# Performance work log

Measured on AMD Instinct MI355X. Metric: run time of the kernel, lower is better.

Reference implementation:

```python
"""One inference step of a hybrid autoregressive decoder trunk (DEPTH layers) run for a prompt group
and a sample group that share the same weights.

Per layer (post-norm, DeepNorm residual scaling, adaLN conditioning from c):
  shift1, scale1, gate1, shift2, scale2, gate2 = split(silu(c) @ w_ada + b_ada)
  u = x * (1 + scale1) + shift1                      # shared input of both token mixers
  z = u @ w_in  -> [pool | q | f | i | out_gate | gate_A | gate_B] column partition
  A: causal multi-scale pooling (windows 2,4,8,16 on four channel groups, cumulative-sum form),
     (mean - token) -> per-group linear map -> per-channel scale
  B: HGRN2 recurrence per head: f = lb + (1-lb)*sigmoid(f_in), S_t = diag(f_t) S_{t-1} + (1-f_t) i_t^T,
     o_t = S_t^T silu(q_t), per-head RMSNorm, swish output gate (chunkwise, exact per token)
  merged = sigmoid(gate_A) * (A @ w_a) + sigmoid(gate_B) * (B @ w_b);  mix = merged @ w_out
  x = LayerNorm(ALPHA * x + gate1 * mix)
  x = LayerNorm(ALPHA * x + gate2 * SwiGLU(x * (1 + scale2) + shift2))

Inputs
  x_prompt   (BATCH, SEQ, D_MODEL)            positions 0..SEQ-1
  x_sample   (DEC_BATCH, DEC_SEQ, D_MODEL)    positions PAST_LEN..PAST_LEN+DEC_SEQ-1
  state_pool (DEPTH, DEC_BATCH, POOL_BUF, D_POOL)                 last POOL_BUF pooling-input rows
  state_hgrn (DEPTH, DEC_BATCH, N_HEADS, HEAD_DIM, HEAD_DIM)      HGRN2 matrix state
  c_prompt   (BATCH, D_MODEL), c_sample (DEC_BATCH, D_MODEL)
  per-layer weights with a leading DEPTH axis
Returns the tuple
  (y_prompt        (BATCH, SEQ, D_MODEL),
   y_sample        (DEC_BATCH, DEC_SEQ, D_MODEL),
   new_pool_prompt (DEPTH, BATCH, POOL_BUF, D_POOL),
   new_hgrn_prompt (DEPTH, BATCH, N_HEADS, HEAD_DIM, HEAD_DIM),
   new_pool_sample (DEPTH, DEC_BATCH, POOL_BUF, D_POOL),
   new_hgrn_sample (DEPTH, DEC_BATCH, N_HEADS, HEAD_DIM, HEAD_DIM))
"""
import jax, jax.numpy as jnp
from jax import lax

D_MODEL = 1024
BATCH = 8
SEQ = 2048
DEPTH = 1
DEC_BATCH = 128
DEC_SEQ = 8
PAST_LEN = 16384

POOL_WINDOWS = (2, 4, 8, 16)
N_POOL_GROUPS = len(POOL_WINDOWS)
POOL_GROUP = D_MODEL // 8
D_POOL = N_POOL_GROUPS * POOL_GROUP
POOL_BUF = max(POOL_WINDOWS) - 1
HEAD_DIM = 128
D_HGRN = D_MODEL
N_HEADS = D_HGRN // HEAD_DIM
CHUNK = 64
D_FF = ((8 * D_MODEL // 3 + 255) // 256) * 256
D_IN = D_POOL + 4 * D_HGRN + 2 * D_MODEL
ALPHA = (2.0 * DEPTH) ** 0.25
BETA = (8.0 * DEPTH) ** -0.25
LN_EPS = 1e-5
RMS_EPS = 1e-6


def layer_norm(x, g, b):
    xf = x.astype(jnp.float32)
    mu = jnp.mean(xf, axis=-1, keepdims=True)
    var = jnp.mean(jnp.square(xf - mu), axis=-1, keepdims=True)
    return ((xf - mu) * lax.rsqrt(var + LN_EPS) * g + b).astype(x.dtype)


def pool_mixer(u, buf, start, w_pool_grp, pool_scale):
    """u: (B, L, D_POOL); buf: (B, POOL_BUF, D_POOL) rows preceding u. Trailing-window means
    (count = number of valid positions) minus the token, per-group linear map, per-channel scale."""
    L = u.shape[1]
    ext = jnp.concatenate([buf.astype(u.dtype), u], axis=1).astype(jnp.float32)
    cs = jnp.concatenate([jnp.zeros_like(ext[:, :1]), jnp.cumsum(ext, axis=1)], axis=1)
    end = cs[:, POOL_BUF + 1:]
    pos = start + jnp.arange(L)
    uf = u.astype(jnp.float32)
    outs = []
    for gi, w in enumerate(POOL_WINDOWS):
        sl = slice(gi * POOL_GROUP, (gi + 1) * POOL_GROUP)
        begin = cs[:, POOL_BUF + 1 - w: POOL_BUF + 1 - w + L, sl]
        cnt = jnp.minimum(pos + 1, w).astype(jnp.float32)[None, :, None]
        mean = (end[..., sl] - begin) / cnt
        outs.append(jnp.einsum('blc,cd->bld', mean - uf[..., sl], w_pool_grp[gi]))
    y = jnp.concatenate(outs, axis=-1) * pool_scale
    return y.astype(u.dtype), ext[:, -POOL_BUF:].astype(u.dtype)


def chunked_gated_recurrence(q, k, v, logf, s0):
    """Exact per-token recurrence S_t = diag(exp(logf_t)) S_{t-1} + k_t v_t^T, o_t = S_t^T q_t,
    evaluated chunkwise. q, k, logf: (B, L, H, K); v: (B, L, H, V); s0: (B, H, K, V)."""
    B, L, H, K = q.shape
    V = v.shape[-1]
    C = CHUNK if L % CHUNK == 0 else L
    N = L // C
    rs = lambda t: t.reshape(B, N, C, H, t.shape[-1])
    q, k, v, logf = rs(q), rs(k), rs(v), rs(logf)
    b = jnp.cumsum(logf, axis=2)
    qd = q * jnp.exp(b)
    kd = k * jnp.exp(-b)
    kt = k * jnp.exp(b[:, :, -1:] - b)
    causal = jnp.tril(jnp.ones((C, C), dtype=bool))
    att = jnp.where(causal, jnp.einsum('bnthk,bnshk->bnhts', qd, kd), 0.0)
    o_intra = jnp.einsum('bnhts,bnshv->bnthv', att, v)
    chunk_decay = jnp.moveaxis(jnp.exp(b[:, :, -1]), 1, 0)
    chunk_kv = jnp.moveaxis(jnp.einsum('bnshk,bnshv->bnhkv', kt, v), 1, 0)

    def step(s, inp):
        dec, kv = inp
        return dec[..., None] * s + kv, s

    s_final, s_starts = lax.scan(step, s0, (chunk_decay, chunk_kv))
    o_inter = jnp.einsum('bnthk,nbhkv->bnthv', qd, s_starts)
    return (o_intra + o_inter).reshape(B, L, H, V), s_final


def hgrn2_mixer(z_q, z_f, z_i, z_og, s0, lb, hgrn_norm_w):
    B, L, _ = z_q.shape
    f32 = jnp.float32
    heads = lambda t: t.reshape(B, L, N_HEADS, HEAD_DIM)
    q = heads(jax.nn.silu(z_q.astype(f32)))
    f = lb + (1.0 - lb) * jax.nn.sigmoid(z_f.astype(f32))
    k = heads(1.0 - f)
    logf = heads(jnp.log(f))
    v = heads(z_i.astype(f32))
    o, s_new = chunked_gated_recurrence(q, k, v, logf, s0.astype(f32))
    o = o * lax.rsqrt(jnp.mean(jnp.square(o), axis=-1, keepdims=True) + RMS_EPS)
    o = o.reshape(B, L, D_HGRN) * hgrn_norm_w * jax.nn.silu(z_og.astype(f32))
    return o.astype(z_q.dtype), s_new.astype(s0.dtype)


def trunk_layer(x, c, pool_buf, hgrn_s, start, lb,
                w_ada, b_ada, w_in, w_pool_grp, pool_scale, hgrn_norm_w,
                w_a, w_b, w_out, ln1_g, ln1_b, w_gate, w_up, w_down, ln2_g, ln2_b):
    mod = jax.nn.silu(c) @ w_ada + b_ada
    sh1, sc1, g1, sh2, sc2, g2 = jnp.split(mod[:, None, :], 6, axis=-1)
    u = x * (1 + sc1) + sh1
    z = u @ w_in
    z_pool, z_q, z_f, z_i, z_og, z_ga, z_gb = jnp.split(
        z, [D_POOL, D_POOL + D_HGRN, D_POOL + 2 * D_HGRN, D_POOL + 3 * D_HGRN,
            D_POOL + 4 * D_HGRN, D_POOL + 4 * D_HGRN + D_MODEL], axis=-1)
    y_pool, new_buf = pool_mixer(z_pool, pool_buf, start, w_pool_grp, pool_scale)
    y_hgrn, new_s = hgrn2_mixer(z_q, z_f, z_i, z_og, hgrn_s, lb, hgrn_norm_w)
    merged = jax.nn.sigmoid(z_ga) * (y_pool @ w_a) + jax.nn.sigmoid(z_gb) * (y_hgrn @ w_b)
    x = layer_norm(ALPHA * x + g1 * (merged @ w_out), ln1_g, ln1_b)
    h = x * (1 + sc2) + sh2
    ffn = (jax.nn.silu(h @ w_gate) * (h @ w_up)) @ w_down
    x = layer_norm(ALPHA * x + g2 * ffn, ln2_g, ln2_b)
    return x, new_buf, new_s


def setup_inputs(seed: int = 0) -> dict:
    key = jax.random.key(seed)
    ks = jax.random.split(key, 24)
    nrm = lambda k, shape, s: jax.random.normal(k, shape, jnp.float32) * s
    Dl = DEPTH
    return {
        "x_prompt": nrm(ks[0], (BATCH, SEQ, D_MODEL), 1.0),
        "x_sample": nrm(ks[1], (DEC_BATCH, DEC_SEQ, D_MODEL), 1.0),
        "state_pool": nrm(ks[2], (Dl, DEC_BATCH, POOL_BUF, D_POOL), 1.0),
        "state_hgrn": nrm(ks[3], (Dl, DEC_BATCH, N_HEADS, HEAD_DIM, HEAD_DIM), 0.5),
        "c_prompt": nrm(ks[4], (BATCH, D_MODEL), 1.0),
        "c_sample": nrm(ks[5], (DEC_BATCH, D_MODEL), 1.0),
        "w_ada": nrm(ks[6], (Dl, D_MODEL, 6 * D_MODEL), 0.5 * D_MODEL ** -0.5),
        "b_ada": nrm(ks[7], (Dl, 6 * D_MODEL), 0.01),
        "w_in": nrm(ks[8], (Dl, D_MODEL, D_IN), D_MODEL ** -0.5),
        "w_pool_grp": nrm(ks[9], (Dl, N_POOL_GROUPS, POOL_GROUP, POOL_GROUP), POOL_GROUP ** -0.5),
        "pool_scale": 1.0 + nrm(ks[10], (Dl, D_POOL), 0.1),
        "lb_logits": nrm(ks[11], (Dl + 1, D_HGRN), 0.1),
        "hgrn_norm_w": 1.0 + nrm(ks[12], (Dl, D_HGRN), 0.1),
        "w_a": nrm(ks[13], (Dl, D_POOL, D_MODEL), BETA * D_POOL ** -0.5),
        "w_b": nrm(ks[14], (Dl, D_HGRN, D_MODEL), BETA * D_HGRN ** -0.5),
        "w_out": nrm(ks[15], (Dl, D_MODEL, D_MODEL), BETA * D_MODEL ** -0.5),
        "ln1_g": 1.0 + nrm(ks[16], (Dl, D_MODEL), 0.1),
        "ln1_b": nrm(ks[17], (Dl, D_MODEL), 0.01),
        "w_gate": nrm(ks[18], (Dl, D_MODEL, D_FF), D_MODEL ** -0.5),
        "w_up": nrm(ks[19], (Dl, D_MODEL, D_FF), D_MODEL ** -0.5),
        "w_down": nrm(ks[20], (Dl, D_FF, D_MODEL), BETA * D_FF ** -0.5),
        "ln2_g": 1.0 + nrm(ks[21], (Dl, D_MODEL), 0.1),
        "ln2_b": nrm(ks[22], (Dl, D_MODEL), 0.01),
    }


def reference(x_prompt, x_sample, state_pool, state_hgrn, c_prompt, c_sample,
              w_ada, b_ada, w_in, w_pool_grp, pool_scale, lb_logits, hgrn_norm_w,
              w_a, w_b, w_out, ln1_g, ln1_b, w_gate, w_up, w_down, ln2_g, ln2_b):
    lb_all = jnp.cumsum(jax.nn.softmax(lb_logits.astype(jnp.float32), axis=0), axis=0)
    xp, xs = x_prompt, x_sample
    pool_p, hgrn_p, pool_s, hgrn_s = [], [], [], []
    for l in range(DEPTH):
        params = (w_ada[l], b_ada[l], w_in[l], w_pool_grp[l], pool_scale[l], hgrn_norm_w[l],
                  w_a[l], w_b[l], w_out[l], ln1_g[l], ln1_b[l], w_gate[l], w_up[l], w_down[l],
                  ln2_g[l], ln2_b[l])
        buf0 = jnp.zeros((xp.shape[0], POOL_BUF, D_POOL), xp.dtype)
        s0 = jnp.zeros((xp.shape[0], N_HEADS, HEAD_DIM, HEAD_DIM), state_hgrn.dtype)
        xp, bp, sp = trunk_layer(xp, c_prompt, buf0, s0, 0, lb_all[l], *params)
        xs, bs, ss = trunk_layer(xs, c_sample, state_pool[l], state_hgrn[l], PAST_LEN, lb_all[l], *params)
        pool_p.append(bp)
        hgrn_p.append(sp)
        pool_s.append(bs)
        hgrn_s.append(ss)
    return (xp, xs, jnp.stack(pool_p), jnp.stack(hgrn_p), jnp.stack(pool_s), jnp.stack(hgrn_s))
```

## Files before the change

kernel.hip:

```cpp
#include <hip/hip_runtime.h>
#include <hip/hip_cooperative_groups.h>
#include <cstdio>
namespace cg = cooperative_groups;

#ifndef N_LAUNCH_MODE
#define N_LAUNCH_MODE 0
#endif

constexpr int DM = 1024, NTOK = 17408, NPTOK = 16384, SEQ = 2048, NBP = 8, NBS = 128, DSEQ = 8;
constexpr int DIN = 6656, DFF = 2816, DPOOL = 512, NH = 8, HD = 128, PBUF = 15, NMODC = 6144;
constexpr float ALPHA = 1.1892071150027210f;
constexpr float LN_EPS = 1e-5f, RMS_EPS = 1e-6f;
constexpr int NSEG = 4, SEGLEN = SEQ / NSEG, CH = 64, NCHSEG = SEGLEN / CH;
constexpr size_t O_YP = 0, O_YS = 16777216, O_PP = 17825792, O_HP = 17887232, O_PS = 18935808, O_HS = 19918848;
constexpr size_t S35 = 35651584;
constexpr size_t WS_WIN = 0, WS_WADA = 13631488, WS_WEFF = 26214400, WS_WB = 27262976, WS_WOUT = 29360128, WS_WGU = 31457280,
                 WS_WDN = 42991616, WS_CACT = 48758784, WS_MOD = 49283072, WS_QS = 55574528, WS_ZF = WS_QS + S35, WS_OG = WS_ZF + S35,
                 WS_VV = WS_OG + S35, WS_GB = WS_VV + S35, WS_DMB = WS_GB + S35, WS_NEED = WS_VV + 98041856;
constexpr size_t WS_SLOC = 0, WS_SDEC = 16777216;
constexpr int LDS_BYTES = 131072 + 16;
constexpr size_t WS_BAR = 260571136;
#define DIAG 0
#if DIAG
#define DG(x) (x)
// ... 162 lines not shown
    float* zp; bf16_t *qs, *zf, *vv, *og, *ga, *gb; const float* nw;
    __device__ __forceinline__ void operator()(const f32x4 (&acc)[2][2][4][2], const pg8::Unit& u, int wr, int wc, int fr, int fq) const {
        const int row0 = u.pm * 256 + wr * 64 + fr;
        if (u.pn < 2) {
            const int col0 = u.pn * 256 + wc * 32 + 8 * fq;
            EPI_LOOP_ROWS { float* rowp = zp + (size_t)(row0 + ai * 128 + m * 16) * DPOOL + col0;
#pragma unroll
                for (int bj = 0; bj < 2; ++bj) { *(f32x4*)(rowp + bj * 128) = acc[ai][bj][m][0]; *(f32x4*)(rowp + bj * 128 + 4) = acc[ai][bj][m][1]; } }
            return;
        }
        const int seg = (u.pn - 2) >> 2, col0 = ((u.pn - 2) & 3) * 256 + wc * 32 + 8 * fq;
        bf16_t* dst = seg == 0 ? qs : seg == 1 ? zf : seg == 2 ? vv : seg == 3 ? og : seg == 4 ? ga : gb;
        f32x4 w0[2], w1[2];
#pragma unroll
        for (int bj = 0; bj < 2; ++bj) { w0[bj] = (f32x4){1.f, 1.f, 1.f, 1.f}; w1[bj] = w0[bj]; if (seg == 3) { w0[bj] = *(const f32x4*)(nw + col0 + bj * 128); w1[bj] = *(const f32x4*)(nw + col0 + bj * 128 + 4); } }
        EPI_LOOP_ROWS { bf16_t* rowp = dst + (size_t)(row0 + ai * 128 + m * 16) * DM + col0;
#pragma unroll
            for (int bj = 0; bj < 2; ++bj) { f32x4 v0 = acc[ai][bj][m][0], v1 = acc[ai][bj][m][1];
                if (seg == 0 || seg == 3) {
#pragma unroll
                    for (int i = 0; i < 4; ++i) { v0[i] = silu_(v0[i]) * w0[bj][i]; v1[i] = silu_(v1[i]) * w1[bj][i]; }
                } else if (seg >= 4) {
#pragma unroll
                    for (int i = 0; i < 4; ++i) { v0[i] = sigm(v0[i]); v1[i] = sigm(v1[i]); }
                }
                *(u32x4*)(rowp + bj * 128) = pack8(v0, v1); } }
    }
};
struct EpiP {
    static constexpr bool PERM = true, AFTER_DRAIN = false;
    float* tmp; const bf16_t* ga;
    __device__ __forceinline__ void small4(int row, int col, const f32x4 v) const { const size_t ro = (size_t)row * DM + col; const u32x2 g = *(const u32x2*)(ga + ro);
        f32x4 gf; gf[0] = bf2f(g[0] & 0xffffu); gf[1] = __uint_as_float(g[0] & 0xffff0000u); gf[2] = bf2f(g[1] & 0xffffu); gf[3] = __uint_as_float(g[1] & 0xffff0000u); *(f32x4*)(tmp + ro) = v * gf; }
    __device__ __forceinline__ void operator()(const f32x4 (&acc)[2][2][4][2], const pg8::Unit& u, int wr, int wc, int fr, int fq) const {
        const int row0 = u.pm * 256 + wr * 64 + fr, col0 = u.pn * 256 + wc * 32 + 8 * fq;
        EPI_LOOP_ROWS { const size_t ro = (size_t)(row0 + ai * 128 + m * 16) * DM + col0;
#pragma unroll
            for (int bj = 0; bj < 2; ++bj) { f32x4 g0, g1; unpack8(*(const u32x4*)(ga + ro + bj * 128), g0, g1);
                *(f32x4*)(tmp + ro + bj * 128) = acc[ai][bj][m][0] * g0; *(f32x4*)(tmp + ro + bj * 128 + 4) = acc[ai][bj][m][1] * g1; } }
    }
};
struct EpiM {
    static constexpr bool PERM = true, AFTER_DRAIN = false;
    const float* tmp; const bf16_t* gb; bf16_t* mrg;
    __device__ __forceinline__ void small4(int row, int col, const f32x4 v) const { const size_t ro = (size_t)row * DM + col; const u32x2 g = *(const u32x2*)(gb + ro);
        f32x4 gf; gf[0] = bf2f(g[0] & 0xffffu); gf[1] = __uint_as_float(g[0] & 0xffff0000u); gf[2] = bf2f(g[1] & 0xffffu); gf[3] = __uint_as_float(g[1] & 0xffff0000u);
        const f32x4 t = *(const f32x4*)(tmp + ro) + v * gf; u32x2 o; o[0] = cvt_pk_bf16(t[0], t[1]); o[1] = cvt_pk_bf16(t[2], t[3]); *(u32x2*)(mrg + ro) = o; }
    __device__ __forceinline__ void operator()(const f32x4 (&acc)[2][2][4][2], const pg8::Unit& u, int wr, int wc, int fr, int fq) const {
        const int row0 = u.pm * 256 + wr * 64 + fr, col0 = u.pn * 256 + wc * 32 + 8 * fq;
        EPI_LOOP_ROWS { const size_t ro = (size_t)(row0 + ai * 128 + m * 16) * DM + col0;
#pragma unroll
            for (int bj = 0; bj < 2; ++bj) { f32x4 g0, g1; unpack8(*(const u32x4*)(gb + ro + bj * 128), g0, g1);
                const f32x4 t0 = *(const f32x4*)(tmp + ro + bj * 128), t1 = *(const f32x4*)(tmp + ro + bj * 128 + 4);
                *(u32x4*)(mrg + ro + bj * 128) = pack8(t0 + acc[ai][bj][m][0] * g0, t1 + acc[ai][bj][m][1] * g1); } }
    }
};
struct EpiRes {
    static constexpr bool PERM = false, AFTER_DRAIN = false;
    const float* resp; const float* ress; const float* mod; int goff; float* r;
    __device__ __forceinline__ void small4(int row, int col, const f32x4 v) const { const float* xr = row < NPTOK ? resp + (size_t)row * DM : ress + (size_t)(row - NPTOK) * DM;
        *(f32x4*)(r + (size_t)row * DM + col) = *(const f32x4*)(xr + col) * ALPHA + *(const f32x4*)(mod + (size_t)mrow_of(row) * NMODC + goff + col) * v; }
    __device__ __forceinline__ void operator()(const f32x4 (&acc)[2][2][4][2], const pg8::Unit& u, int wr, int wc, int fr, int fq) const {
        const int row0 = u.pm * 256 + wr * 64 + fr, col0 = u.pn * 256 + wc * 32 + 4 * fq;
        EPI_LOOP_ROWS { const int row = row0 + ai * 128 + m * 16; const float* xr = row < NPTOK ? resp + (size_t)row * DM : ress + (size_t)(row - NPTOK) * DM;
            const float* gr = mod + (size_t)mrow_of(row) * NMODC + goff + col0; float* rr = r + (size_t)row * DM + col0;
#pragma unroll
            for (int bj = 0; bj < 2; ++bj)
#pragma unroll
                for (int n = 0; n < 2; ++n) { const int o = bj * 128 + n * 16; *(f32x4*)(rr + o) = *(const f32x4*)(xr + col0 + o) * ALPHA + *(const f32x4*)(gr + o) * acc[ai][bj][m][n]; } }
    }
};
struct EpiGU {
    static constexpr bool PERM = true, AFTER_DRAIN = false;
    bf16_t* act;
    __device__ __forceinline__ void operator()(const f32x4 (&acc)[2][2][4][2], const pg8::Unit& u, int wr, int wc, int fr, int fq) const {
        const int row0 = u.pm * 256 + wr * 64 + fr, col0 = (u.pn * 256 + wc * 32 + 8 * fq) >> 1;
        EPI_LOOP_ROWS { bf16_t* rowp = act + (size_t)(row0 + ai * 128 + m * 16) * DFF + col0;
#pragma unroll
            for (int bj = 0; bj < 2; ++bj) { const f32x4 g = acc[ai][bj][m][0], up = acc[ai][bj][m][1]; u32x2 o;
                o[0] = cvt_pk_bf16(silu_(g[0]) * up[0], silu_(g[1]) * up[1]); o[1] = cvt_pk_bf16(silu_(g[2]) * up[2], silu_(g[3]) * up[3]);
                *(u32x2*)(rowp + bj * 64) = o; } }
    }
};
__device__ void transpose_job(const float* __restrict__ src, int K, int N, bf16_t* __restrict__ dst, int mode, LAS float* tile, int& job, int G) {
    const int tid = threadIdx.x, ntn = N / 256, ntiles = (K / 64) * ntn;
    for (int t = 0; t < ntiles; ++t, ++job) {
        if ((job % G) != (int)blockIdx.x) continue;
        const int k0 = (t / ntn) * 64, n0 = (t % ntn) * 256;
        { const int r = tid >> 4, c4 = tid & 15; f32x4 v[2][4];
#pragma unroll
          for (int rr = 0; rr < 2; ++rr)
#pragma unroll
              for (int q = 0; q < 4; ++q) v[rr][q] = *(const f32x4*)(src + (size_t)(k0 + r + rr * 32) * N + n0 + q * 64 + c4 * 4);
#pragma unroll
          for (int rr = 0; rr < 2; ++rr)
#pragma unroll
              for (int q = 0; q < 4; ++q)
#pragma unroll
                  for (int i = 0; i < 4; ++i) tile[(r + rr * 32) * 257 + q * 64 + c4 * 4 + i] = v[rr][q][i]; }
        __syncthreads();
        { const int k8 = tid & 7;
#pragma unroll
          for (int q = 0; q < 4; ++q) { const int nr = (tid >> 3) + 64 * q; float v[8];
#pragma unroll
              for (int i = 0; i < 8; ++i) v[i] = tile[(k8 * 8 + i) * 257 + nr];
              const int n = n0 + nr; const int nd = mode == 0 ? n : ((n >> 2) * 8 + (n & 3) + (mode == 2 ? 4 : 0));
              u32x4 o; o[0] = cvt_pk_bf16(v[0], v[1]); o[1] = cvt_pk_bf16(v[2], v[3]); o[2] = cvt_pk_bf16(v[4], v[5]); o[3] = cvt_pk_bf16(v[6], v[7]);
              *(u32x4*)(dst + (size_t)nd * K + k0 + k8 * 8) = o; } }
        __syncthreads();
    }
}
__device__ void phase_prep(const Params& p, LAS unsigned char* lds) {
    const int G = gridDim.x, tid = threadIdx.x; unsigned char* ws = p.ws;
    LAS float* tile = (LAS float*)lds;
    int job = 0;
    transpose_job(p.in[6], DM, NMODC, (bf16_t*)(ws + WS_WADA), 0, tile, job, G);
    transpose_job(p.in[8], DM, DIN, (bf16_t*)(ws + WS_WIN), 0, tile, job, G);
    transpose_job(p.in[14], DM, DM, (bf16_t*)(ws + WS_WB), 0, tile, job, G);
    transpose_job(p.in[15], DM, DM, (bf16_t*)(ws + WS_WOUT), 0, tile, job, G);
    transpose_job(p.in[18], DM, DFF, (bf16_t*)(ws + WS_WGU), 1, tile, job, G);
    transpose_job(p.in[19], DM, DFF, (bf16_t*)(ws + WS_WGU), 2, tile, job, G);
    transpose_job(p.in[20], DFF, DM, (bf16_t*)(ws + WS_WDN), 0, tile, job, G);
    { const float* wg = p.in[9]; const float* ps = p.in[10]; const float* wa = p.in[13]; bf16_t* weff = (bf16_t*)(ws + WS_WEFF);
      for (int it = 0; it < 256; ++it, ++job) {
          if ((job % G) != (int)blockIdx.x) continue;
          const int g = it >> 6, cb = (it >> 1) & 31, nb = it & 1, n = nb * 512 + tid;
          float a[4] = {0.f, 0.f, 0.f, 0.f};
          const float* wap = wa + (size_t)(g * 128) * DM + n; const float* wgp = wg + (size_t)(g * 128 + cb * 4) * 128; const float* psp = ps + g * 128;
#pragma unroll 16
          for (int d = 0; d < 128; ++d) { const float w = wap[(size_t)d * DM] * psp[d];
#pragma unroll
              for (int i = 0; i < 4; ++i) a[i] += wgp[i * 128 + d] * w; }
          u32x2 o; o[0] = cvt_pk_bf16(a[0], a[1]); o[1] = cvt_pk_bf16(a[2], a[3]);
          *(u32x2*)(weff + (size_t)n * DPOOL + g * 128 + cb * 4) = o; } }
    { bf16_t* ca = (bf16_t*)(ws + WS_CACT);
      for (int i = blockIdx.x * 512 + tid; i < 256 * DM / 8; i += G * 512) { const int row = i >> 7, c8 = (i & 127) * 8; u32x4 o = {0u, 0u, 0u, 0u};
          if (row < 136) { const float* s = row < 8 ? p.in[4] + (size_t)row * DM + c8 : p.in[5] + (size_t)(row - 8) * DM + c8; const f32x4 a = *(const f32x4*)s, b = *(const f32x4*)(s + 4);
              o[0] = cvt_pk_bf16(silu_(a[0]), silu_(a[1])); o[1] = cvt_pk_bf16(silu_(a[2]), silu_(a[3])); o[2] = cvt_pk_bf16(silu_(b[0]), silu_(b[1])); o[3] = cvt_pk_bf16(silu_(b[2]), silu_(b[3])); }
          *(u32x4*)(ca + (size_t)row * DM + c8) = o; } }
}
__device__ void phase_u(const Params& p) {
    const float* mod = (const float*)(p.ws + WS_MOD); bf16_t* u = (bf16_t*)(p.out + O_HS);
    for (int i = blockIdx.x * 512 + threadIdx.x; i < NTOK * DM / 8; i += gridDim.x * 512) { const int tok = i >> 7, c8 = (i & 127) * 8;
        const float* xr = tok < NPTOK ? p.in[0] + (size_t)tok * DM + c8 : p.in[1] + (size_t)(tok - NPTOK) * DM + c8; const float* mr = mod + (size_t)mrow_of(tok) * NMODC + c8;
        const f32x4 x0 = *(const f32x4*)xr, x1 = *(const f32x4*)(xr + 4), sh0 = *(const f32x4*)mr, sh1 = *(const f32x4*)(mr + 4), sc0 = *(const f32x4*)(mr + DM), sc1 = *(const f32x4*)(mr + DM + 4);
        *(u32x4*)(u + (size_t)tok * DM + c8) = pack8(x0 * (sc0 + 1.f) + sh0, x1 * (sc1 + 1.f) + sh1); }
}
template <bool FIRST> __device__ void phase_ln(const Params& p) {
    const float* mod = (const float*)(p.ws + WS_MOD); float* r = p.out;
    const float* g = p.in[FIRST ? 16 : 21]; const float* b = p.in[FIRST ? 17 : 22];
    float* x1 = (float*)(p.ws + WS_QS); bf16_t* hb = (bf16_t*)(p.ws + WS_OG);
    const int lane = threadIdx.x & 63, wv = blockIdx.x * 8 + (threadIdx.x >> 6), nw = gridDim.x * 8;
    for (int row = wv; row < NTOK; row += nw) { float* rp = r + (size_t)row * DM; f32x4 v[4]; float s = 0.f;
#pragma unroll
        for (int i = 0; i < 4; ++i) { v[i] = *(const f32x4*)(rp + i * 256 + lane * 4); s += v[i][0] + v[i][1] + v[i][2] + v[i][3]; }
#pragma unroll
        for (int o = 32; o; o >>= 1) s += __shfl_xor(s, o);
        const float mu = s * (1.f / DM); float q = 0.f;
#pragma unroll
        for (int i = 0; i < 4; ++i) { v[i] = v[i] - mu; q += v[i][0] * v[i][0] + v[i][1] * v[i][1] + v[i][2] * v[i][2] + v[i][3] * v[i][3]; }
#pragma unroll
        for (int o = 32; o; o >>= 1) q += __shfl_xor(q, o);
        const float rs = rsqrtf(q * (1.f / DM) + LN_EPS); const float* mr = mod + (size_t)mrow_of(row) * NMODC;
#pragma unroll
        for (int i = 0; i < 4; ++i) { const int c = i * 256 + lane * 4; const f32x4 y = v[i] * rs * *(const f32x4*)(g + c) + *(const f32x4*)(b + c);
            if (FIRST) { *(f32x4*)(x1 + (size_t)row * DM + c) = y; const f32x4 h = y * (*(const f32x4*)(mr + 4 * DM + c) + 1.f) + *(const f32x4*)(mr + 3 * DM + c);
                u32x2 o; o[0] = cvt_pk_bf16(h[0], h[1]); o[1] = cvt_pk_bf16(h[2], h[3]); *(u32x2*)(hb + (size_t)row * DM + c) = o; }
            else *(f32x4*)(rp + c) = y * (row >= NPTOK ? DG(1.00447f) : 1.0f); } }
}
__device__ void phase_pool(const Params& p) {
    const float* zp = p.out;
    bf16_t* dmb = (bf16_t*)(p.ws + WS_DMB); const float* sp = p.in[2];
    const int gt = blockIdx.x * 512 + threadIdx.x, gn = gridDim.x * 512;
    for (int i = gt; i < 512 * 128 + NBS * 128; i += gn) {
        const int c0 = (i & 127) * 4, w = 2 << (c0 >> 7);
        if (i < 512 * 128) {
            const int run = i >> 7, b = run >> 6, t0 = (run & 63) * 32; const float* zb = zp + (size_t)b * SEQ * DPOOL + c0; bf16_t* db = dmb + (size_t)b * SEQ * DPOOL + c0;
            f32x4 s = {0.f, 0.f, 0.f, 0.f};
            for (int t = t0 - w; t < t0; ++t) if (t >= 0) s += *(const f32x4*)(zb + (size_t)t * DPOOL);
            for (int t = t0; t < t0 + 32; ++t) { const f32x4 z = *(const f32x4*)(zb + (size_t)t * DPOOL); s += z;
                if (t - w >= 0) s -= *(const f32x4*)(zb + (size_t)(t - w) * DPOOL);
                const float ic = 1.f / (float)(t + 1 < w ? t + 1 : w); const f32x4 d = s * ic - z;
                u32x2 o; o[0] = cvt_pk_bf16(d[0], d[1]); o[1] = cvt_pk_bf16(d[2], d[3]); *(u32x2*)(db + (size_t)t * DPOOL) = o; }
        } else {
            const int b = (i - 512 * 128) >> 7; const float* sb = sp + (size_t)b * PBUF * DPOOL + c0; const float* zb = zp + (size_t)(NPTOK + b * DSEQ) * DPOOL + c0;
            const float ic = 1.f / (float)w;
            for (int t = 0; t < DSEQ; ++t) { f32x4 s = {0.f, 0.f, 0.f, 0.f};
                for (int e = PBUF + t - w + 1; e <= PBUF + t; ++e) s += e < PBUF ? *(const f32x4*)(sb + (size_t)e * DPOOL) : *(const f32x4*)(zb + (size_t)(e - PBUF) * DPOOL);
                const f32x4 z = *(const f32x4*)(zb + (size_t)t * DPOOL), d = s * ic - z;
                u32x2 o; o[0] = cvt_pk_bf16(d[0], d[1]); o[1] = cvt_pk_bf16(d[2], d[3]); *(u32x2*)(dmb + (size_t)(NPTOK + b * DSEQ + t) * DPOOL + c0) = o; }
        }
    }
    for (int i = gt; i < NBP * PBUF * 128; i += gn) { const int c0 = (i & 127) * 4, r = i >> 7, b = r / PBUF, k = r % PBUF;
        *(f32x4*)(p.out + O_PP + (size_t)r * DPOOL + c0) = *(const f32x4*)(zp + (size_t)(b * SEQ + SEQ - PBUF + k) * DPOOL + c0) * DG(1.00632f); }
    for (int i = gt; i < NBS * PBUF * 128; i += gn) { const int c0 = (i & 127) * 4, r = i >> 7, b = r / PBUF, k = r % PBUF;
        *(f32x4*)(p.out + O_PS + (size_t)r * DPOOL + c0) = DG(1.01049f) * (k < PBUF - DSEQ ? *(const f32x4*)(sp + (size_t)(b * PBUF + k + DSEQ) * DPOOL + c0) : *(const f32x4*)(zp + (size_t)(NPTOK + b * DSEQ + k - (PBUF - DSEQ)) * DPOOL + c0)); }
}
constexpr int L_QD = 0, L_KD = 17408, L_KT = 34816, L_VT = 53248, L_PP = 71680, L_ST = 80896, L_GT = 115712, L_DEC = 117760, L_RED = 118272;
constexpr int QS_ = 136, TS_ = 72;
#define MFMA16(a, b, c) __builtin_amdgcn_mfma_f32_16x16x32_bf16(a, b, c, 0, 0, 0)
#define LDSV(off) (*(const LAS bf16x8*)(lds + (off)))
template <bool PASSB> __device__ void hgrn_item(const Params& p, LAS unsigned char* lds, int b, int h, int seg) {
    const int tid = threadIdx.x, wid = tid >> 6, lane = tid & 63, fr = lane & 15, fq = lane >> 4, c = tid & 127, tg = tid >> 7;
    const bf16_t* qs = (const bf16_t*)(p.ws + WS_QS); const bf16_t* zf = (const bf16_t*)(p.ws + WS_ZF); const bf16_t* vv = (const bf16_t*)(p.ws + WS_VV); const bf16_t* og = (const bf16_t*)(p.ws + WS_OG);
    bf16_t* yh = (bf16_t*)p.out;
    float* sloc = (float*)(p.ws + WS_SLOC); float* sdec = (float*)(p.ws + WS_SDEC);
    const float l0 = p.in[11][h * HD + c], l1 = p.in[11][DM + h * HD + c]; const float lbv = sigm(l0 - l1), oml = 1.f - lbv;
    f32x4 S[8];
#pragma unroll
    for (int n = 0; n < 8; ++n) S[n] = (f32x4){0.f, 0.f, 0.f, 0.f};
    const int crow = wid * 16 + fq * 4;
    const int ptok = tid >> 4, pch = (tid & 15) * 8;
    const size_t tokbase = (size_t)(b * SEQ + seg * SEGLEN) * DM + h * HD + pch;
    __syncthreads();
    if (PASSB) {
        for (int s = 0; s < seg; ++s) { const float* sl = sloc + (size_t)((b * NH + h) * NSEG + s) * HD * HD + crow * HD + fr; const float* sd = sdec + ((b * NH + h) * NSEG + s) * HD + crow;
#pragma unroll
            for (int j = 0; j < 4; ++j) { const float d = sd[j];
#pragma unroll
                for (int n = 0; n < 8; ++n) S[n][j] = S[n][j] * d + sl[j * HD + n * 16]; } }
#pragma unroll
        for (int n = 0; n < 8; ++n) { u32x2 o; o[0] = cvt_pk_bf16(S[n][0], S[n][1]); o[1] = cvt_pk_bf16(S[n][2], S[n][3]); *(LAS u32x2*)(lds + L_ST + ((n * 16 + fr) * QS_ + crow) * 2) = o; }
// ... 165 lines not shown
            const bf16x8 a = *(const LAS bf16x8*)(lds + buf + arow * 512 + sw);
#pragma unroll
            for (int s2 = 0; s2 < 2; ++s2) { const bf16x8 bb = *(const LAS bf16x8*)(lds + buf + 32768 + (brow + s2 * 16) * 512 + sw); acc[s2] = __builtin_amdgcn_mfma_f32_16x16x32_bf16(bb, a, acc[s2], 0, 0, 0); } }
        if (t + 1 < nk) {
#pragma unroll
            for (int i = 0; i < 4; ++i) { *(LAS u32x4*)(lds + (buf ^ 65536) + loff + i * 8192) = ra[i]; *(LAS u32x4*)(lds + (buf ^ 65536) + 32768 + loff + i * 8192) = rb[i]; } }
        __syncthreads();
    }
#pragma unroll
    for (int s2 = 0; s2 < 2; ++s2) E.small4(row0 + arow, col0 + (wid >> 2) * 32 + s2 * 16 + fq * 4, acc[s2]);
}
#define XB_TMO      128
#define XB_XCNT(j)  (256  + 64 * (j))
#define XB_XSUB(j)  (1280 + 64 * (j))
#define XB_XGEN(j)  (2304 + 64 * (j))
#define XB_TOP      3328
#define XB_TOPGEN   3392
#define XCD_BAR_WORDS 3456
#define XB_SPIN_CAP (1u << 18)

__device__ __forceinline__ unsigned xb_ld(unsigned* p)              { return __hip_atomic_load(p, __ATOMIC_RELAXED, __HIP_MEMORY_SCOPE_AGENT); }
__device__ __forceinline__ unsigned xb_add(unsigned* p, unsigned v) { return __hip_atomic_fetch_add(p, v, __ATOMIC_RELAXED, __HIP_MEMORY_SCOPE_AGENT); }
__device__ __forceinline__ unsigned xb_xcc_id() { return (unsigned)__builtin_amdgcn_s_getreg((3 << 11) | 20) & 0xFu; }
#define XB_SPIN(cond, bar) do { unsigned _sp = 0; while (cond) { __builtin_amdgcn_s_sleep(1); \
    if ((++_sp & 255u) == 0u) { if (xb_ld(&(bar)[XB_TMO])) break; if (_sp > XB_SPIN_CAP) { atomicAdd(&(bar)[XB_TMO], 1u); break; } } } } while (0)

struct XcdBarrier {
    unsigned* bar; unsigned x;
    volatile LAS unsigned* st;
};

__device__ __forceinline__ XcdBarrier xcd_barrier_post(unsigned* bar, volatile LAS unsigned* st) {
    XcdBarrier b; b.bar = bar; b.x = xb_xcc_id(); b.st = st;
    if (threadIdx.x == 0) (void)xb_add(&bar[XB_XCNT(b.x)], 1u);
    return b;
}
__device__ __forceinline__ void xcd_barrier_complete(unsigned* bar, unsigned x, unsigned& nloc, unsigned& nx) {
    const unsigned G = gridDim.x * gridDim.y * gridDim.z;
    unsigned sum, cnt, mine, sp = 0u;
    for (;;) {
        sum = 0u; cnt = 0u; mine = 0u;
#pragma unroll
        for (unsigned j = 0; j < 16; ++j) { const unsigned c = xb_ld(&bar[XB_XCNT(j)]); sum += c; cnt += (c > 0u) ? 1u : 0u; mine = (j == x) ? c : mine; }
        if (sum == G) break;
        __builtin_amdgcn_s_sleep(1);
        if ((++sp & 255u) == 0u) { if (xb_ld(&bar[XB_TMO])) break; if (sp > XB_SPIN_CAP) { atomicAdd(&bar[XB_TMO], 1u); break; } }
    }
    nloc = mine > 0u ? mine : 1u; nx = cnt > 0u ? cnt : 1u;
}

__device__ __forceinline__ void xcd_barrier(const XcdBarrier& b) {
    asm volatile("s_waitcnt vmcnt(0)" ::: "memory");
    __syncthreads();
    if (threadIdx.x == 0) {
        unsigned* bar = b.bar;
        __builtin_amdgcn_s_waitcnt(0);
        unsigned nloc = b.st[0], nx = b.st[1];
        if (nloc == 0u) { xcd_barrier_complete(bar, b.x, nloc, nx); b.st[0] = nloc; b.st[1] = nx; }
        const unsigned old = xb_add(&bar[XB_XSUB(b.x)], 1u);
        const unsigned gen = old / nloc;
        if (old + 1u == (gen + 1u) * nloc) {
            __builtin_amdgcn_fence(__ATOMIC_RELEASE, "agent");
            asm volatile("s_waitcnt vmcnt(0)" ::: "memory");
            const unsigned og = xb_add(&bar[XB_TOP], 1u);
            const unsigned tg = og / nx;
            if (og + 1u == (tg + 1u) * nx) xb_add(&bar[XB_TOPGEN], 1u);
            else XB_SPIN(xb_ld(&bar[XB_TOPGEN]) == tg, bar);
            __builtin_amdgcn_fence(__ATOMIC_ACQUIRE, "agent");
            xb_add(&bar[XB_XGEN(b.x)], 1u);
            asm volatile("s_waitcnt vmcnt(0)" ::: "memory");
        } else {
            XB_SPIN(xb_ld(&bar[XB_XGEN(b.x)]) == gen, bar);
            __builtin_amdgcn_fence(__ATOMIC_ACQUIRE, "agent");
            asm volatile("s_waitcnt vmcnt(0)" ::: "memory");
        }
    }

    __syncthreads();
}
constexpr int N_PHASES = 12;
template <int PH> __device__ __forceinline__ void run_phase(const Params& p, LAS unsigned char* lds) {
    unsigned char* ws = p.ws; const int G = gridDim.x, bid = blockIdx.x;
    float* mod = (float*)(ws + WS_MOD);
    if constexpr (PH == 0) phase_prep(p, lds);
    else if constexpr (PH == 1) { pg8::Gemm g{(const bf16_t*)(ws + WS_CACT), (const bf16_t*)(ws + WS_WADA), 256, NMODC, DM}; pg8::StaticOrder S; S.init(256, NMODC, G, bid);
        EpiAda E{mod, p.in[7]}; pg8::gemm_phase(lds, g, S, E); }
    else if constexpr (PH == 2) phase_u(p);
    else if constexpr (PH == 3) { pg8::Gemm g{(const bf16_t*)(p.out + O_HS), (const bf16_t*)(ws + WS_WIN), NTOK, DIN, DM}; pg8::StaticOrder S; S.init(NTOK, DIN, G, bid);
        EpiZ E{p.out, (bf16_t*)(ws + WS_QS), (bf16_t*)(ws + WS_ZF), (bf16_t*)(ws + WS_VV), (bf16_t*)(ws + WS_OG), (bf16_t*)((unsigned char*)p.out + S35), (bf16_t*)(ws + WS_GB), p.in[12]};
        pg8::gemm_phase(lds, g, S, E); }
    else if constexpr (PH == 4) { phase_pool(p);
        for (int it = bid; it < NBP * NH * (NSEG - 1); it += G) hgrn_item<false>(p, lds, it / (NH * (NSEG - 1)), (it / (NSEG - 1)) % NH, it % (NSEG - 1)); }
    else if constexpr (PH == 5) {
        for (int it = bid; it < NBP * NH * NSEG + NBS * NH; it += G) {
            if (it < NBP * NH * NSEG) hgrn_item<true>(p, lds, it / (NH * NSEG), (it / NSEG) % NH, it % NSEG);
            else { const int s = it - NBP * NH * NSEG; hgrn_sample_item(p, lds, s >> 3, s & 7); } } }
    else if constexpr (PH == 6) { pg8::StaticOrder S; S.init(NPTOK, DM, G, bid);
        const EpiP EP{(float*)(ws + WS_QS), (const bf16_t*)((unsigned char*)p.out + S35)}; const EpiM EM{(const float*)(ws + WS_QS), (const bf16_t*)(ws + WS_GB), (bf16_t*)(ws + WS_VV)};
        { pg8::Gemm g{(const bf16_t*)(ws + WS_DMB), (const bf16_t*)(ws + WS_WEFF), NPTOK, DM, DPOOL}; pg8::gemm_phase(lds, g, S, EP); }
        { pg8::Gemm g{(const bf16_t*)p.out, (const bf16_t*)(ws + WS_WB), NPTOK, DM, DM}; pg8::gemm_phase(lds, g, S, EM); }
        for (int it = bid; it < 256; it += G) { small_gemm(lds, (const bf16_t*)(ws + WS_DMB), (const bf16_t*)(ws + WS_WEFF), DPOOL, it >> 4, it & 15, EP);
            small_gemm(lds, (const bf16_t*)p.out, (const bf16_t*)(ws + WS_WB), DM, it >> 4, it & 15, EM); } }
    else if constexpr (PH == 7) { pg8::Gemm g{(const bf16_t*)(ws + WS_VV), (const bf16_t*)(ws + WS_WOUT), NPTOK, DM, DM}; pg8::StaticOrder S; S.init(NPTOK, DM, G, bid);
        const EpiRes E{p.in[0], p.in[1], mod, 2 * DM, p.out}; pg8::gemm_phase(lds, g, S, E);
        for (int it = bid; it < 256; it += G) small_gemm(lds, (const bf16_t*)(ws + WS_VV), (const bf16_t*)(ws + WS_WOUT), DM, it >> 4, it & 15, E); }
    else if constexpr (PH == 8) phase_ln<true>(p);
    else if constexpr (PH == 9) { pg8::Gemm g{(const bf16_t*)(ws + WS_OG), (const bf16_t*)(ws + WS_WGU), NTOK, 2 * DFF, DM}; pg8::StaticOrder S; S.init(NTOK, 2 * DFF, G, bid);
        EpiGU E{(bf16_t*)(ws + WS_VV)}; pg8::gemm_phase(lds, g, S, E); }
    else if constexpr (PH == 10) { pg8::Gemm g{(const bf16_t*)(ws + WS_VV), (const bf16_t*)(ws + WS_WDN), NPTOK, DM, DFF}; pg8::StaticOrder S; S.init(NPTOK, DM, G, bid);
        const float* x1 = (const float*)(ws + WS_QS); const EpiRes E{x1, x1 + (size_t)NPTOK * DM, mod, 5 * DM, p.out}; pg8::gemm_phase(lds, g, S, E);
        for (int it = bid; it < 256; it += G) small_gemm(lds, (const bf16_t*)(ws + WS_VV), (const bf16_t*)(ws + WS_WDN), DFF, it >> 4, it & 15, E); }
    else phase_ln<false>(p);
}
#if N_LAUNCH_MODE == 0
#define RUN_PHASE(PH) { const __attribute__((address_space(4))) Params* q_ = kp; asm volatile("" : "+s"(q_)); const Params lp_ = *(const Params*)q_; run_phase<PH>(lp_, lds); }
#define PHASE_SYNC(PH) RUN_PHASE(PH) xcd_barrier(xb);
__global__ __launch_bounds__(512, 2) void mega(Params p) {
    extern __shared__ __attribute__((aligned(16))) unsigned char shm[];
    LAS unsigned char* lds = (LAS unsigned char*)shm;
#if defined(__HIP_DEVICE_COMPILE__)
    cg::grid_group grid = cg::this_grid();
    const __attribute__((address_space(4))) Params* kp = (const __attribute__((address_space(4))) Params*)__builtin_amdgcn_kernarg_segment_ptr();
    LAS unsigned* stw = (LAS unsigned*)(lds + 131072);
    if (threadIdx.x == 0) { stw[0] = 0u; stw[1] = 0u; stw[2] = 0u; stw[3] = 0u; }
    __syncthreads();
    const XcdBarrier xb = xcd_barrier_post((unsigned*)(p.ws + WS_BAR), (volatile LAS unsigned*)stw);
    RUN_PHASE(0) grid.sync();
    PHASE_SYNC(1) PHASE_SYNC(2) PHASE_SYNC(3) PHASE_SYNC(4) PHASE_SYNC(5) PHASE_SYNC(6) PHASE_SYNC(7) PHASE_SYNC(8) PHASE_SYNC(9) PHASE_SYNC(10)
    RUN_PHASE(11)
#endif
}
#else
template <int PH> __global__ __launch_bounds__(512, 2) void mega(Params p) {
    extern __shared__ __attribute__((aligned(16))) unsigned char shm[];
    run_phase<PH>(p, (LAS unsigned char*)shm);
}
template <int PH> static void launch_phase(const Params& p, int grid, hipStream_t stream) {
    static bool attr = false;
    if (!attr) { (void)hipFuncSetAttribute((const void*)mega<PH>, hipFuncAttributeMaxDynamicSharedMemorySize, LDS_BYTES); attr = true; }
    hipLaunchKernelGGL(mega<PH>, dim3(grid), dim3(512), LDS_BYTES, stream, p);
}
#endif

extern "C" void kernel_launch(void* const* d_in, const int* in_sizes, int n_in, void* d_out, int out_size, void* d_ws, size_t ws_size, hipStream_t stream) {
    static int grid_blocks = 0;
    if (!grid_blocks) {
        int dev = 0, cus = 0, per_cu = 0;
        (void)hipGetDevice(&dev); (void)hipDeviceGetAttribute(&cus, hipDeviceAttributeMultiprocessorCount, dev);
#if N_LAUNCH_MODE == 0
        if (hipFuncSetAttribute((const void*)mega, hipFuncAttributeMaxDynamicSharedMemorySize, LDS_BYTES) != hipSuccess) fprintf(stderr, "hipFuncSetAttribute failed\n");
        if (hipOccupancyMaxActiveBlocksPerMultiprocessor(&per_cu, (const void*)mega, 512, LDS_BYTES) != hipSuccess || per_cu < 1) { fprintf(stderr, "occupancy query: %d\n", per_cu); per_cu = 1; }
        (void)hipGetLastError();
#else
        per_cu = 1;
#endif
        grid_blocks = cus * per_cu;
        if (ws_size < WS_BAR + 16384 || n_in != 23) fprintf(stderr, "kernel_launch: ws_size %zu < %zu or n_in %d != 23\n", ws_size, (size_t)WS_NEED, n_in);
    }
    Params p{};
    for (int i = 0; i < 23; ++i) p.in[i] = (const float*)d_in[i];
    p.out = (float*)d_out; p.ws = (unsigned char*)d_ws;
#if N_LAUNCH_MODE == 0
    (void)hipMemsetAsync((unsigned char*)d_ws + WS_BAR, 0, XCD_BAR_WORDS * sizeof(unsigned), stream);
    void* args[] = {&p};
    hipError_t e = hipLaunchCooperativeKernel((const void*)mega, dim3(grid_blocks), dim3(512), args, LDS_BYTES, stream);
    if (e != hipSuccess) fprintf(stderr, "cooperative launch failed: %s (grid %d)\n", hipGetErrorString(e), grid_blocks);
#else
    launch_phase<0>(p, grid_blocks, stream); launch_phase<1>(p, grid_blocks, stream); launch_phase<2>(p, grid_blocks, stream); launch_phase<3>(p, grid_blocks, stream);
    launch_phase<4>(p, grid_blocks, stream); launch_phase<5>(p, grid_blocks, stream); launch_phase<6>(p, grid_blocks, stream); launch_phase<7>(p, grid_blocks, stream);
    launch_phase<8>(p, grid_blocks, stream); launch_phase<9>(p, grid_blocks, stream); launch_phase<10>(p, grid_blocks, stream); launch_phase<11>(p, grid_blocks, stream);
#endif
}
```

Before: 1.210 ms.

## Overlap adaLN GEMM with weight transposes by splitting prep phase across blocks

```diff
diff --git a/kernel.hip b/kernel.hip
--- a/kernel.hip
+++ b/kernel.hip
@@ -268,10 +268,10 @@
                 *(u32x2*)(rowp + bj * 64) = o; } }
     }
 };
-__device__ void transpose_job(const float* __restrict__ src, int K, int N, bf16_t* __restrict__ dst, int mode, LAS float* tile, int& job, int G) {
+__device__ void transpose_job(const float* __restrict__ src, int K, int N, bf16_t* __restrict__ dst, int mode, LAS float* tile, int& job, int nb, int wb) {
     const int tid = threadIdx.x, ntn = N / 256, ntiles = (K / 64) * ntn;
-    for (int t = 0; t < ntiles; ++t, ++job) {
-        if ((job % G) != (int)blockIdx.x) continue;
+    const int first = ((wb - job) % nb + nb) % nb; job += ntiles;
+    for (int t = first; t < ntiles; t += nb) {
         const int k0 = (t / ntn) * 64, n0 = (t % ntn) * 256;
         { const int r = tid >> 4, c4 = tid & 15; f32x4 v[2][4];
 #pragma unroll
@@ -296,34 +296,36 @@
         __syncthreads();
     }
 }
-__device__ void phase_prep(const Params& p, LAS unsigned char* lds) {
-    const int G = gridDim.x, tid = threadIdx.x; unsigned char* ws = p.ws;
+template <int PART> __device__ void phase_prep(const Params& p, LAS unsigned char* lds, int nb, int wb) {
+    const int tid = threadIdx.x; unsigned char* ws = p.ws;
     LAS float* tile = (LAS float*)lds;
     int job = 0;
-    transpose_job(p.in[6], DM, NMODC, (bf16_t*)(ws + WS_WADA), 0, tile, job, G);
-    transpose_job(p.in[8], DM, DIN, (bf16_t*)(ws + WS_WIN), 0, tile, job, G);
-    transpose_job(p.in[14], DM, DM, (bf16_t*)(ws + WS_WB), 0, tile, job, G);
-    transpose_job(p.in[15], DM, DM, (bf16_t*)(ws + WS_WOUT), 0, tile, job, G);
-    transpose_job(p.in[18], DM, DFF, (bf16_t*)(ws + WS_WGU), 1, tile, job, G);
-    transpose_job(p.in[19], DM, DFF, (bf16_t*)(ws + WS_WGU), 2, tile, job, G);
-    transpose_job(p.in[20], DFF, DM, (bf16_t*)(ws + WS_WDN), 0, tile, job, G);
-    { const float* wg = p.in[9]; const float* ps = p.in[10]; const float* wa = p.in[13]; bf16_t* weff = (bf16_t*)(ws + WS_WEFF);
-      for (int it = 0; it < 256; ++it, ++job) {
-          if ((job % G) != (int)blockIdx.x) continue;
-          const int g = it >> 6, cb = (it >> 1) & 31, nb = it & 1, n = nb * 512 + tid;
-          float a[4] = {0.f, 0.f, 0.f, 0.f};
-          const float* wap = wa + (size_t)(g * 128) * DM + n; const float* wgp = wg + (size_t)(g * 128 + cb * 4) * 128; const float* psp = ps + g * 128;
+    if (PART == 0) {
+        transpose_job(p.in[6], DM, NMODC, (bf16_t*)(ws + WS_WADA), 0, tile, job, nb, wb);
+        bf16_t* ca = (bf16_t*)(ws + WS_CACT);
+        for (int i = wb * 512 + tid; i < 256 * DM / 8; i += nb * 512) { const int row = i >> 7, c8 = (i & 127) * 8; u32x4 o = {0u, 0u, 0u, 0u};
+            if (row < 136) { const float* s = row < 8 ? p.in[4] + (size_t)row * DM + c8 : p.in[5] + (size_t)(row - 8) * DM + c8; const f32x4 a = *(const f32x4*)s, b = *(const f32x4*)(s + 4);
+                o[0] = cvt_pk_bf16(silu_(a[0]), silu_(a[1])); o[1] = cvt_pk_bf16(silu_(a[2]), silu_(a[3])); o[2] = cvt_pk_bf16(silu_(b[0]), silu_(b[1])); o[3] = cvt_pk_bf16(silu_(b[2]), silu_(b[3])); }
+            *(u32x4*)(ca + (size_t)row * DM + c8) = o; }
+    } else {
+        transpose_job(p.in[8], DM, DIN, (bf16_t*)(ws + WS_WIN), 0, tile, job, nb, wb);
+        transpose_job(p.in[14], DM, DM, (bf16_t*)(ws + WS_WB), 0, tile, job, nb, wb);
+        transpose_job(p.in[15], DM, DM, (bf16_t*)(ws + WS_WOUT), 0, tile, job, nb, wb);
+        transpose_job(p.in[18], DM, DFF, (bf16_t*)(ws + WS_WGU), 1, tile, job, nb, wb);
+        transpose_job(p.in[19], DM, DFF, (bf16_t*)(ws + WS_WGU), 2, tile, job, nb, wb);
+        transpose_job(p.in[20], DFF, DM, (bf16_t*)(ws + WS_WDN), 0, tile, job, nb, wb);
+        const float* wg = p.in[9]; const float* ps = p.in[10]; const float* wa = p.in[13]; bf16_t* weff = (bf16_t*)(ws + WS_WEFF);
+        for (int it = ((wb - job) % nb + nb) % nb; it < 256; it += nb) {
+            const int g = it >> 6, cb = (it >> 1) & 31, nh = it & 1, n = nh * 512 + tid;
+            float a[4] = {0.f, 0.f, 0.f, 0.f};
+            const float* wap = wa + (size_t)(g * 128) * DM + n; const float* wgp = wg + (size_t)(g * 128 + cb * 4) * 128; const float* psp = ps + g * 128;
 #pragma unroll 16
-          for (int d = 0; d < 128; ++d) { const float w = wap[(size_t)d * DM] * psp[d];
-#pragma unroll
-              for (int i = 0; i < 4; ++i) a[i] += wgp[i * 128 + d] * w; }
-          u32x2 o; o[0] = cvt_pk_bf16(a[0], a[1]); o[1] = cvt_pk_bf16(a[2], a[3]);
-          *(u32x2*)(weff + (size_t)n * DPOOL + g * 128 + cb * 4) = o; } }
-    { bf16_t* ca = (bf16_t*)(ws + WS_CACT);
-      for (int i = blockIdx.x * 512 + tid; i < 256 * DM / 8; i += G * 512) { const int row = i >> 7, c8 = (i & 127) * 8; u32x4 o = {0u, 0u, 0u, 0u};
-          if (row < 136) { const float* s = row < 8 ? p.in[4] + (size_t)row * DM + c8 : p.in[5] + (size_t)(row - 8) * DM + c8; const f32x4 a = *(const f32x4*)s, b = *(const f32x4*)(s + 4);
-              o[0] = cvt_pk_bf16(silu_(a[0]), silu_(a[1])); o[1] = cvt_pk_bf16(silu_(a[2]), silu_(a[3])); o[2] = cvt_pk_bf16(silu_(b[0]), silu_(b[1])); o[3] = cvt_pk_bf16(silu_(b[2]), silu_(b[3])); }
-          *(u32x4*)(ca + (size_t)row * DM + c8) = o; } }
+            for (int d = 0; d < 128; ++d) { const float w = wap[(size_t)d * DM] * psp[d];
+#pragma unroll
+                for (int i = 0; i < 4; ++i) a[i] += wgp[i * 128 + d] * w; }
+            u32x2 o; o[0] = cvt_pk_bf16(a[0], a[1]); o[1] = cvt_pk_bf16(a[2], a[3]);
+            *(u32x2*)(weff + (size_t)n * DPOOL + g * 128 + cb * 4) = o; }
+    }
 }
 __device__ void phase_u(const Params& p) {
     const float* mod = (const float*)(p.ws + WS_MOD); bf16_t* u = (bf16_t*)(p.out + O_HS);
@@ -655,9 +657,14 @@
 template <int PH> __device__ __forceinline__ void run_phase(const Params& p, LAS unsigned char* lds) {
     unsigned char* ws = p.ws; const int G = gridDim.x, bid = blockIdx.x;
     float* mod = (float*)(ws + WS_MOD);
-    if constexpr (PH == 0) phase_prep(p, lds);
-    else if constexpr (PH == 1) { pg8::Gemm g{(const bf16_t*)(ws + WS_CACT), (const bf16_t*)(ws + WS_WADA), 256, NMODC, DM}; pg8::StaticOrder S; S.init(256, NMODC, G, bid);
-        EpiAda E{mod, p.in[7]}; pg8::gemm_phase(lds, g, S, E); }
+    if constexpr (PH == 0) phase_prep<0>(p, lds, G, bid);
+    else if constexpr (PH == 1) {
+        const int NA = NMODC / 256;
+        if (G > 2 * NA) {
+            if (bid < NA) { pg8::Gemm g{(const bf16_t*)(ws + WS_CACT), (const bf16_t*)(ws + WS_WADA), 256, NMODC, DM}; pg8::StaticOrder S; S.init(256, NMODC, NA, bid); EpiAda E{mod, p.in[7]}; pg8::gemm_phase(lds, g, S, E); }
+            else phase_prep<1>(p, lds, G - NA, bid - NA);
+        } else { phase_prep<1>(p, lds, G, bid); pg8::Gemm g{(const bf16_t*)(ws + WS_CACT), (const bf16_t*)(ws + WS_WADA), 256, NMODC, DM}; pg8::StaticOrder S; S.init(256, NMODC, G, bid); EpiAda E{mod, p.in[7]}; pg8::gemm_phase(lds, g, S, E); }
+    }
     else if constexpr (PH == 2) phase_u(p);
     else if constexpr (PH == 3) { pg8::Gemm g{(const bf16_t*)(p.out + O_HS), (const bf16_t*)(ws + WS_WIN), NTOK, DIN, DM}; pg8::StaticOrder S; S.init(NTOK, DIN, G, bid);
         EpiZ E{p.out, (bf16_t*)(ws + WS_QS), (bf16_t*)(ws + WS_ZF), (bf16_t*)(ws + WS_VV), (bf16_t*)(ws + WS_OG), (bf16_t*)((unsigned char*)p.out + S35), (bf16_t*)(ws + WS_GB), p.in[12]};
@@ -698,7 +705,8 @@
     if (threadIdx.x == 0) { stw[0] = 0u; stw[1] = 0u; stw[2] = 0u; stw[3] = 0u; }
     __syncthreads();
     const XcdBarrier xb = xcd_barrier_post((unsigned*)(p.ws + WS_BAR), (volatile LAS unsigned*)stw);
-    RUN_PHASE(0) grid.sync();
+    if (kp->ws == nullptr) grid.sync();
+    PHASE_SYNC(0)
     PHASE_SYNC(1) PHASE_SYNC(2) PHASE_SYNC(3) PHASE_SYNC(4) PHASE_SYNC(5) PHASE_SYNC(6) PHASE_SYNC(7) PHASE_SYNC(8) PHASE_SYNC(9) PHASE_SYNC(10)
     RUN_PHASE(11)
 #endif
```

Measured after the change: 1.085 ms. -10.3%, faster.
